# Kernel optimization log

Measured on AMD Instinct MI355X. Metric: run time of the kernel, lower is better.

Reference implementation:

```python
"""Hybrid interleaved decoder trunk: 4 post-norm (DeepNorm) layers.

Layer i uses token mixer (i mod 3): 0 = differential attention, 1 = dilated
sliding-window attention (LongNet-style mixture of dilations), 2 = gated linear
attention (GLA, chunked). Every mixer is causal. Every layer is followed by a
dense squared-ReLU MLP. Positional scheme: ALiBi on all softmax heads.
Residual update: x <- LayerNorm(alpha * x + sublayer(x)).

Inputs : x (BATCH, SEQ, D_MODEL) float32 plus per-layer parameters.
Output : (BATCH, SEQ, D_MODEL) float32.
"""
import math
import jax, jax.numpy as jnp
from jax import lax

D_MODEL = 1024
BATCH = 8
SEQ = 4096
DEPTH = 4

N_MIXERS = 3
DA_HEADS = 8
DA_HEAD_DIM = 64
Q_BLOCK = 128
DIL_GROUPS = ((128, 1), (512, 4), (2048, 16))
DIL_HEADS = 8
DIL_HEAD_DIM = 128
DIL_BLOCK = 128
GLA_HEADS = 4
GLA_DK = D_MODEL // 2
GLA_DV = D_MODEL
GLA_GATE_RANK = 16
GLA_TAU = 16.0
GLA_CHUNK = 64
D_FF = 4 * D_MODEL
ALPHA = (2 * DEPTH) ** 0.25
BETA = (8 * DEPTH) ** -0.25
LN_EPS = 1e-5
RMS_EPS = 1e-6


def layer_norm(x, g, b):
    xf = x.astype(jnp.float32)
    mu = jnp.mean(xf, axis=-1, keepdims=True)
    var = jnp.mean(jnp.square(xf - mu), axis=-1, keepdims=True)
    return ((xf - mu) * lax.rsqrt(var + LN_EPS) * g + b).astype(x.dtype)


def rms_norm(x, g):
    xf = x.astype(jnp.float32)
    return (xf * lax.rsqrt(jnp.mean(xf * xf, axis=-1, keepdims=True) + RMS_EPS) * g).astype(x.dtype)


def alibi_slopes(n_heads):
    return 2.0 ** (-8.0 * jnp.arange(1, n_heads + 1, dtype=jnp.float32) / n_heads)


def diff_lambda_init(layer_idx):
    return 0.8 - 0.6 * math.exp(-0.3 * layer_idx)


def diff_attention(x, w_in, lam_q1, lam_k1, lam_q2, lam_k2, subln_g, w_out, lambda_init):
    B, S, _ = x.shape
    H, d = DA_HEADS, DA_HEAD_DIM
    q, k, v = jnp.split(x @ w_in, 3, axis=-1)
    q = q.reshape(B, S, H, 2, d).transpose(0, 2, 3, 1, 4)
    k = k.reshape(B, S, H, 2, d).transpose(0, 2, 3, 1, 4)
    v = v.reshape(B, S, H, 2 * d).transpose(0, 2, 1, 3)
    lam = (jnp.exp(jnp.sum(lam_q1.astype(jnp.float32) * lam_k1.astype(jnp.float32)))
           - jnp.exp(jnp.sum(lam_q2.astype(jnp.float32) * lam_k2.astype(jnp.float32)))
           + lambda_init)
    slopes = alibi_slopes(H)
    scale = d ** -0.5
    outs = []
    for blk in range(S // Q_BLOCK):
        q0 = blk * Q_BLOCK
        kv_len = q0 + Q_BLOCK
        s = jnp.einsum('bhmqd,bhmkd->bhmqk', q[:, :, :, q0:kv_len],
                       k[:, :, :, :kv_len]).astype(jnp.float32) * scale
        dist = (q0 + jnp.arange(Q_BLOCK))[:, None] - jnp.arange(kv_len)[None, :]
        bias = -slopes[:, None, None] * dist.astype(jnp.float32)
        s = jnp.where(dist >= 0, s + bias[None, :, None], -jnp.inf)
        p = jax.nn.softmax(s, axis=-1)
        a = p[:, :, 0] - lam * p[:, :, 1]
        outs.append(jnp.einsum('bhqk,bhkd->bhqd', a.astype(v.dtype), v[:, :, :kv_len]))
    o = jnp.concatenate(outs, axis=2)
    o = rms_norm(o, subln_g) * (1.0 - lambda_init)
    return o.transpose(0, 2, 1, 3).reshape(B, S, H * 2 * d) @ w_out


def strided_window_attention(q, k, v, window, dil, slopes):
    """q,k,v [B,S,H,dh]. Query t attends to t, t-dil, ..., t-window (causal).
    Keys are gathered by stride: position s = l*dil + r goes to phase r, index l,
    so the dilated window becomes a contiguous band of window/dil keys.
    Returns output [B,S,H,dh] and log softmax denominator [B,S,H]."""
    B, S, H, dh = q.shape
    L = S // dil
    W = window // dil
    BLK = DIL_BLOCK
    nb = -(-L // BLK)
    Lp = nb * BLK

    def to_phase(t):
        t = t.reshape(B, L, dil, H, dh).transpose(0, 2, 3, 1, 4)
        return jnp.pad(t, ((0, 0), (0, 0), (0, 0), (0, Lp - L), (0, 0)))

    def with_prev(t):
        t = jnp.pad(t, ((0, 0), (0, 0), (0, 0), (BLK, 0), (0, 0)))
        prev = t[:, :, :, :Lp].reshape(B, dil, H, nb, BLK, dh)
        cur = t[:, :, :, BLK:].reshape(B, dil, H, nb, BLK, dh)
        return jnp.concatenate([prev, cur], axis=4)

    qb = to_phase(q).reshape(B, dil, H, nb, BLK, dh)
    kb = with_prev(to_phase(k))
    vb = with_prev(to_phase(v))
    s = jnp.einsum('brhnqd,brhnkd->brhnqk', qb, kb).astype(jnp.float32) * (dh ** -0.5)
    qi = jnp.arange(BLK)
    kj = jnp.arange(2 * BLK)
    dist = qi[:, None] + BLK - kj[None, :]
    kpos = jnp.arange(nb)[:, None] * BLK + kj[None, :] - BLK
    valid = ((dist >= 0) & (dist <= W))[None] & (kpos >= 0)[:, None, :]
    bias = -slopes[:, None, None] * (dist * dil).astype(jnp.float32)
    s = jnp.where(valid, s + bias[:, None], -jnp.inf)
    lse = jax.nn.logsumexp(s, axis=-1)
    p = jnp.exp(s - lse[..., None])
    o = jnp.einsum('brhnqk,brhnkd->brhnqd', p.astype(vb.dtype), vb)
    o = o.reshape(B, dil, H, Lp, dh)[:, :, :, :L].transpose(0, 3, 1, 2, 4).reshape(B, S, H, dh)
    lse = lse.reshape(B, dil, H, Lp)[..., :L].transpose(0, 3, 1, 2).reshape(B, S, H)
    return o, lse


def dilated_attention(x, w_in, w_out):
    B, S, _ = x.shape
    H, dh = DIL_HEADS, DIL_HEAD_DIM
    G = len(DIL_GROUPS)
    qkv = (x @ w_in).reshape(B, S, G, 3, H, dh)
    slopes = alibi_slopes(H)
    outs, lses = [], []
    for g, (window, dil) in enumerate(DIL_GROUPS):
        o, lse = strided_window_attention(qkv[:, :, g, 0], qkv[:, :, g, 1], qkv[:, :, g, 2],
                                          window, dil, slopes)
        outs.append(o)
        lses.append(lse)
    wts = jax.nn.softmax(jnp.stack(lses, axis=0), axis=0)
    o = jnp.sum(wts[..., None].astype(x.dtype) * jnp.stack(outs, axis=0), axis=0)
    return o.reshape(B, S, H * dh) @ w_out


def gla_attention(x, w_in, w_gate2, b_gate, gnorm_g, w_out):
    B, S, _ = x.shape
    H, C = GLA_HEADS, GLA_CHUNK
    dk, dv = GLA_DK // H, GLA_DV // H
    nc = S // C
    proj = x @ w_in
    q, k, v, r, g_low = jnp.split(
        proj, [GLA_DK, 2 * GLA_DK, 2 * GLA_DK + GLA_DV, 2 * GLA_DK + 2 * GLA_DV], axis=-1)
    log_a = jax.nn.log_sigmoid((g_low @ w_gate2 + b_gate).astype(jnp.float32)) / GLA_TAU

    def chunked(t, d):
        return t.astype(jnp.float32).reshape(B, nc, C, H, d).transpose(1, 0, 3, 2, 4)

    qc = chunked(q, dk) * (dk ** -0.5)
    kc = chunked(k, dk)
    vc = chunked(v, dv)
    bcum = jnp.cumsum(chunked(log_a, dk), axis=3)
    b_last = bcum[:, :, :, -1:]
    q_dec = qc * jnp.exp(bcum)
    k_intra = kc * jnp.exp(-bcum)
    k_state = kc * jnp.exp(b_last - bcum)
    causal = jnp.tril(jnp.ones((C, C), dtype=bool))
    s = jnp.where(causal, jnp.einsum('nbhqd,nbhkd->nbhqk', q_dec, k_intra), 0.0)
    o_intra = jnp.einsum('nbhqk,nbhkd->nbhqd', s, vc)

    def step(state, inp):
        q_c, k_c, v_c, decay = inp
        o = jnp.einsum('bhqd,bhde->bhqe', q_c, state)
        state = state * decay[:, :, 0, :, None] + jnp.einsum('bhkd,bhke->bhde', k_c, v_c)
        return state, o

    state0 = jnp.zeros((B, H, dk, dv), jnp.float32)
    _, o_inter = lax.scan(step, state0, (q_dec, k_state, vc, jnp.exp(b_last)))
    o = rms_norm(o_intra + o_inter, gnorm_g)
    o = o.transpose(1, 0, 3, 2, 4).reshape(B, S, H * dv).astype(x.dtype)
    o = o * jax.nn.silu(r)
    return o @ w_out


def squared_relu_mlp(x, w1, w2):
    return jnp.square(jax.nn.relu(x @ w1)) @ w2


def setup_inputs(seed: int = 0) -> dict:
    key = jax.random.key(seed)
    keys = iter(jax.random.split(key, 96))

    def dense(fan_in, fan_out, scale=1.0):
        return jax.random.normal(next(keys), (fan_in, fan_out), jnp.float32) * (scale * fan_in ** -0.5)

    def gain(n):
        return 1.0 + 0.02 * jax.random.normal(next(keys), (n,), jnp.float32)

    def small(n, scale=0.02):
        return scale * jax.random.normal(next(keys), (n,), jnp.float32)

    inputs = {"x": jax.random.normal(next(keys), (BATCH, SEQ, D_MODEL), jnp.float32)}
    for i in range(DEPTH):
        p = f"l{i}_"
        kind = i % N_MIXERS
        if kind == 0:
            inputs[p + "w_in"] = dense(D_MODEL, 3 * DA_HEADS * 2 * DA_HEAD_DIM)
            inputs[p + "lam_q1"] = small(DA_HEAD_DIM, 0.1)
            inputs[p + "lam_k1"] = small(DA_HEAD_DIM, 0.1)
            inputs[p + "lam_q2"] = small(DA_HEAD_DIM, 0.1)
            inputs[p + "lam_k2"] = small(DA_HEAD_DIM, 0.1)
            inputs[p + "subln_g"] = gain(2 * DA_HEAD_DIM)
            inputs[p + "w_out"] = dense(DA_HEADS * 2 * DA_HEAD_DIM, D_MODEL, BETA)
        elif kind == 1:
            inputs[p + "w_in"] = dense(D_MODEL, len(DIL_GROUPS) * 3 * DIL_HEADS * DIL_HEAD_DIM)
            inputs[p + "w_out"] = dense(DIL_HEADS * DIL_HEAD_DIM, D_MODEL, BETA)
        else:
            inputs[p + "w_in"] = dense(D_MODEL, 2 * GLA_DK + 2 * GLA_DV + GLA_GATE_RANK)
            inputs[p + "w_gate2"] = dense(GLA_GATE_RANK, GLA_DK)
            inputs[p + "b_gate"] = small(GLA_DK, 0.5)
            inputs[p + "gnorm_g"] = gain(GLA_DV // GLA_HEADS)
            inputs[p + "w_out"] = dense(GLA_DV, D_MODEL, BETA)
        inputs[p + "ln1_g"] = gain(D_MODEL)
        inputs[p + "ln1_b"] = small(D_MODEL)
        inputs[p + "w_ff1"] = dense(D_MODEL, D_FF)
        inputs[p + "w_ff2"] = dense(D_FF, D_MODEL, BETA)
        inputs[p + "ln2_g"] = gain(D_MODEL)
        inputs[p + "ln2_b"] = small(D_MODEL)
    return inputs


def reference(x,
              l0_w_in, l0_lam_q1, l0_lam_k1, l0_lam_q2, l0_lam_k2, l0_subln_g, l0_w_out,
              l0_ln1_g, l0_ln1_b, l0_w_ff1, l0_w_ff2, l0_ln2_g, l0_ln2_b,
              l1_w_in, l1_w_out,
              l1_ln1_g, l1_ln1_b, l1_w_ff1, l1_w_ff2, l1_ln2_g, l1_ln2_b,
              l2_w_in, l2_w_gate2, l2_b_gate, l2_gnorm_g, l2_w_out,
              l2_ln1_g, l2_ln1_b, l2_w_ff1, l2_w_ff2, l2_ln2_g, l2_ln2_b,
              l3_w_in, l3_lam_q1, l3_lam_k1, l3_lam_q2, l3_lam_k2, l3_subln_g, l3_w_out,
              l3_ln1_g, l3_ln1_b, l3_w_ff1, l3_w_ff2, l3_ln2_g, l3_ln2_b):
    layer_params = (
        ((l0_w_in, l0_lam_q1, l0_lam_k1, l0_lam_q2, l0_lam_k2, l0_subln_g, l0_w_out),
         (l0_ln1_g, l0_ln1_b, l0_w_ff1, l0_w_ff2, l0_ln2_g, l0_ln2_b)),
        ((l1_w_in, l1_w_out),
         (l1_ln1_g, l1_ln1_b, l1_w_ff1, l1_w_ff2, l1_ln2_g, l1_ln2_b)),
        ((l2_w_in, l2_w_gate2, l2_b_gate, l2_gnorm_g, l2_w_out),
         (l2_ln1_g, l2_ln1_b, l2_w_ff1, l2_w_ff2, l2_ln2_g, l2_ln2_b)),
        ((l3_w_in, l3_lam_q1, l3_lam_k1, l3_lam_q2, l3_lam_k2, l3_subln_g, l3_w_out),
         (l3_ln1_g, l3_ln1_b, l3_w_ff1, l3_w_ff2, l3_ln2_g, l3_ln2_b)),
    )
    for i in range(DEPTH):
        mix_p, (g1, b1, w1, w2, g2, b2) = layer_params[i]
        kind = i % N_MIXERS
        if kind == 0:
            y = diff_attention(x, *mix_p, lambda_init=diff_lambda_init(i))
        elif kind == 1:
            y = dilated_attention(x, *mix_p)
        else:
            y = gla_attention(x, *mix_p)
        x = layer_norm(ALPHA * x + y, g1, b1)
        x = layer_norm(ALPHA * x + squared_relu_mlp(x, w1, w2), g2, b2)
    return x
```

## Files before the change

kernel.hip:

```cpp
#include <hip/hip_runtime.h>
#include <hip/hip_cooperative_groups.h>
#include <cstdio>
namespace cg = cooperative_groups;

#ifndef MULTI_LAUNCH
#define MULTI_LAUNCH 0
#endif

#define REP_MIXG 1
#define REP_FFN1 1
#define REP_DIL0 1
#define REP_GATE 1
#define REP_SCAN 1
#define REP_DIFF 1
#define REP_PREP 1
#define DI __device__ __forceinline__
#define LAS __attribute__((address_space(3)))
typedef unsigned short bf16_t;
typedef short bf16x8 __attribute__((ext_vector_type(8)));
typedef short s16x4 __attribute__((ext_vector_type(4)));
typedef float f32x2 __attribute__((ext_vector_type(2)));
typedef float f32x4 __attribute__((ext_vector_type(4)));
typedef float f32x16 __attribute__((ext_vector_type(16)));
typedef unsigned u32x2 __attribute__((ext_vector_type(2)));
// ... 11 lines not shown
    const float* in[46];
    float* out;
    unsigned char* ws;
    int ph_lo, ph_hi;
};

DI unsigned pk2(float lo, float hi) { f32x2 f = {lo, hi}; bf2_t v = __builtin_convertvector(f, bf2_t); return __builtin_bit_cast(unsigned, v); }
DI bf16_t f2bf(float x) { return (bf16_t)(pk2(x, 0.f) & 0xffffu); }
DI float bf2f(bf16_t v) { return __uint_as_float(((unsigned)v) << 16); }
DI float wave_sum(float v) {
#pragma unroll
    for (int o = 1; o < 64; o <<= 1) v += __shfl_xor(v, o);
    return v;
}
DI int mk_tid(int wv) { int w = wv; asm volatile("" : "+s"(w)); int l = __builtin_amdgcn_mbcnt_hi(~0u, __builtin_amdgcn_mbcnt_lo(~0u, 0u)); asm volatile("" : "+v"(l)); return w * 64 + l; }
DI size_t opq_off(size_t o) { asm volatile("" : "+s"(o)); return o; }
DI int opaque_bid() { int b = blockIdx.x; asm volatile("" : "+s"(b)); return b; }
DI float fexp2(float x) { return __builtin_amdgcn_exp2f(x); }
DI int crow(int i, int hh) { return (i & 3) + 8 * (i >> 2) + 4 * hh; }
#define MFMA32(a, b, c) __builtin_amdgcn_mfma_f32_32x32x16_bf16((a), (b), (c), 0, 0, 0)
DI bf16x8 cat44(s16x4 lo, s16x4 hi) { return __builtin_shufflevector(lo, hi, 0, 1, 2, 3, 4, 5, 6, 7); }
DI bf16x8 pack8(const f32x16& x, int s) {
    u32x4 w;
    w.x = pk2(x[8 * s + 0], x[8 * s + 1]); w.y = pk2(x[8 * s + 2], x[8 * s + 3]);
    w.z = pk2(x[8 * s + 4], x[8 * s + 5]); w.w = pk2(x[8 * s + 6], x[8 * s + 7]);
    return __builtin_bit_cast(bf16x8, w);
}
DI f32x16 zero16() { f32x16 z; for (int i = 0; i < 16; ++i) z[i] = 0.f; return z; }

constexpr int BM = 256, BK = 64, HALF = 128, HTB = HALF * BK * 2, NXCD = 8, WGM = 8;
DI int lds_byte(int r, int c) { const int st = (r >> 4) * 2 + (c >> 5), rr = r & 15, cc = c & 31, ob = rr * 64 + cc * 2; return st * 1024 + (ob ^ (((ob >> 9) & 1) << 5)); }
// ... 20 lines not shown
        const int row0 = u.pm * BM + wr * 64 + fr; const int col0 = u.pn * BM + wc * 32 + 8 * fq;
#pragma unroll
        for (int ai = 0; ai < 2; ++ai)
#pragma unroll
            for (int m = 0; m < 4; ++m) { bf16_t* rowp = O + (size_t)(row0 + ai * HALF + m * 16) * ldc + col0;
#pragma unroll
                for (int bj = 0; bj < 2; ++bj) { f32x4 v0 = acc[ai][bj][m][0], v1 = acc[ai][bj][m][1];
                    if (ACT == 1) {
#pragma unroll
                        for (int j = 0; j < 4; ++j) { float a = fmaxf(v0[j], 0.f), b = fmaxf(v1[j], 0.f); v0[j] = a * a; v1[j] = b * b; } }
                    u32x4 w; w.x = pk2(v0[0], v0[1]); w.y = pk2(v0[2], v0[3]); w.z = pk2(v1[0], v1[1]); w.w = pk2(v1[2], v1[3]);
                    *(u32x4*)(rowp + bj * HALF) = w; } }
    }
};
struct EpiRes {
    static constexpr bool PERM = false;
    const float* res; float* out; const float* st; const float* lg; const float* lb;
    DI void operator()(const f32x4 (&acc)[2][2][4][2], const Unit& u, int wr, int wc, int fr, int fq) const {
        const int row0 = u.pm * BM + wr * 64 + fr, col0 = u.pn * BM + wc * 32 + 4 * fq;
        if (st) {
            f32x4 gv[2][2], bv[2][2];
#pragma unroll
            for (int bj = 0; bj < 2; ++bj)
#pragma unroll
                for (int n = 0; n < 2; ++n) { gv[bj][n] = *(const f32x4*)(lg + col0 + bj * HALF + n * 16); bv[bj][n] = *(const f32x4*)(lb + col0 + bj * HALF + n * 16); }
#pragma unroll
            for (int ai = 0; ai < 2; ++ai)
#pragma unroll
                for (int m = 0; m < 4; ++m) { const int row = row0 + ai * HALF + m * 16; const size_t ro = (size_t)row * DM + col0;
                    const f32x2 ms = *(const f32x2*)(st + 2 * row);
#pragma unroll
                    for (int bj = 0; bj < 2; ++bj)
#pragma unroll
                        for (int n = 0; n < 2; ++n) { const f32x4 r = *(const f32x4*)(res + ro + bj * HALF + n * 16);
                            const f32x4 x = (r - ms.x) * ms.y * gv[bj][n] + bv[bj][n];
                            *(f32x4*)(out + ro + bj * HALF + n * 16) = x * ALPHA_RES + acc[ai][bj][m][n]; } }
        } else {
#pragma unroll
            for (int ai = 0; ai < 2; ++ai)
#pragma unroll
                for (int m = 0; m < 4; ++m) { const size_t ro = (size_t)(row0 + ai * HALF + m * 16) * DM + col0;
#pragma unroll
                    for (int bj = 0; bj < 2; ++bj)
#pragma unroll
                        for (int n = 0; n < 2; ++n) { const f32x4 r = *(const f32x4*)(res + ro + bj * HALF + n * 16);
                            *(f32x4*)(out + ro + bj * HALF + n * 16) = r * ALPHA_RES + acc[ai][bj][m][n]; } }
        }
    }
};

template <class Epi>
DI void gemm_phase(int wv, LAS unsigned char* lds, const GemmD g, const Epi& E) {
    const int tid = mk_tid(wv), wid = __builtin_amdgcn_readfirstlane(tid >> 6), lane = tid & 63, wr = wid >> 2, wc = wid & 3, fr = lane & 15, fq = lane >> 4;
    const int K = g.K, nt = K / BK;
    const int ldbe = g.ldb * g.dil;
    unsigned voffA[2], voffB[2];
#pragma unroll
    for (int i = 0; i < 2; ++i) { int R, C; stage_rc(tid * 16 + i * 8192, R, C); const int Rb = Epi::PERM ? ((R & ~31) + perm32(R & 31)) : R;
        voffA[i] = (unsigned)(R * g.lda + C) * 2u; voffB[i] = (unsigned)(Rb * ldbe + C) * 2u; }
    const size_t kstep = (size_t)(BK * 2);
    const size_t hstepA = (size_t)HALF * g.lda * 2, hstepB = (size_t)HALF * ldbe * 2;
    const unsigned ldsw = (unsigned)wid * 1024u;
// ... 116 lines not shown
        transpose_item(w2, 4096, 1024, 32, wb_2, scr, r, lane);
    }
}
DI void xconvert(int wv, const float* x, bf16_t* xb) {
    const size_t n8 = (size_t)M_TOK * DM / 8;
    const size_t st_ = (size_t)gridDim.x * 512;
    for (size_t i = (size_t)opaque_bid() * 512 + mk_tid(wv); i < n8; i += 4 * st_) {
        f32x4 a[4], b[4];
#pragma unroll
        for (int u = 0; u < 4; ++u) { const size_t j = (i + u * st_ < n8) ? i + u * st_ : i; a[u] = ((const f32x4*)x)[2 * j]; b[u] = ((const f32x4*)x)[2 * j + 1]; }
#pragma unroll
        for (int u = 0; u < 4; ++u) if (i + u * st_ < n8) { u32x4 w; w.x = pk2(a[u].x, a[u].y); w.y = pk2(a[u].z, a[u].w); w.z = pk2(b[u].x, b[u].y); w.w = pk2(b[u].z, b[u].w);
            ((u32x4*)xb)[i + u * st_] = w; }
    }
}
DI void ln_phase(int wv, const float* x, float* xo, float* st, const float* g, const float* bta, bf16_t* xb) {
    const int tid = mk_tid(wv), wid = tid >> 6, lane = tid & 63; const int bid = opaque_bid();
    f32x4 gv[4], bv[4];
#pragma unroll
    for (int j = 0; j < 4; ++j) { gv[j] = ((const f32x4*)g)[lane + 64 * j]; bv[j] = ((const f32x4*)bta)[lane + 64 * j]; }
    const int nw = gridDim.x * 8;
    constexpr int R = 4;
    for (int row0 = bid * 8 + wid; row0 < M_TOK; row0 += R * nw) {
        f32x4 v[R][4];
#pragma unroll
        for (int r = 0; r < R; ++r) { const int row = (row0 + r * nw < M_TOK) ? row0 + r * nw : row0;
#pragma unroll
            for (int j = 0; j < 4; ++j) v[r][j] = ((const f32x4*)(x + (size_t)row * DM))[lane + 64 * j]; }
#pragma unroll
        for (int r = 0; r < R; ++r) {
            const int row = row0 + r * nw;
            if (row < M_TOK) {
                float s_ = 0.f;
#pragma unroll
                for (int j = 0; j < 4; ++j) s_ += (v[r][j].x + v[r][j].y) + (v[r][j].z + v[r][j].w);
                const float mean = wave_sum(s_) * (1.f / DM); float s2 = 0.f;
#pragma unroll
                for (int j = 0; j < 4; ++j) { v[r][j] = v[r][j] - mean; s2 += (v[r][j].x * v[r][j].x + v[r][j].y * v[r][j].y) + (v[r][j].z * v[r][j].z + v[r][j].w * v[r][j].w); }
                const float rstd = 1.f / sqrtf(wave_sum(s2) * (1.f / DM) + 1e-5f);
                if (lane == 0) *(f32x2*)(st + 2 * row) = (f32x2){mean, rstd};
                u32x2* o8 = (u32x2*)(xb + (size_t)row * DM) + lane;
#pragma unroll
                for (int j = 0; j < 4; ++j) { const f32x4 y = v[r][j] * rstd * gv[j] + bv[j]; if (xo) ((f32x4*)(xo + (size_t)row * DM) + lane)[64 * j] = y; u32x2 w; w.x = pk2(y.x, y.y); w.y = pk2(y.z, y.w); o8[64 * j] = w; }
            }
        }
    }
}

constexpr int DA_KP = 272, DA_VP = 144, DA_KB = 64 * DA_KP, DA_BUF = DA_KB + 128 * DA_VP;
DI void diff_attn_phase(int wv, LAS unsigned char* lds, const bf16_t* qk, const bf16_t* vt, bf16_t* ob, const float* lq1, const float* lk1, const float* lq2, const float* lk2,
                        const float* subg, int layer_idx) {
    const int tid = mk_tid(wv), wid = __builtin_amdgcn_readfirstlane(tid >> 6), lane = tid & 63, rr = lane & 31, hh = lane >> 5; const int bid = opaque_bid();
    const int map = wid >> 2, qsub = wid & 3;
    int li_ = layer_idx; asm volatile("" : "+s"(li_)); const float lambda_init = (li_ == 0) ? 0.2f : 0.5560582041f;
    const float d1 = wave_sum(lq1[lane] * lk1[lane]), d2 = wave_sum(lq2[lane] * lk2[lane]);
    const float lam = expf(d1) - expf(d2) + lambda_init;
    LAS float* xch = (LAS float*)lds;
    const float c1 = 0.125f * LOG2E;
// ... 174 lines not shown
        bf16_t* obrow = ob + qrow * 1024 + head * 128;
        const float f = inv * bw, il = 1.f / lrun;
#pragma unroll
        for (int d = 0; d < 4; ++d)
#pragma unroll
            for (int gq = 0; gq < 4; ++gq) { const int dv0 = d * 32 + 8 * gq + 4 * hh;
                f32x4 o = {O[d][4 * gq] * f, O[d][4 * gq + 1] * f, O[d][4 * gq + 2] * f, O[d][4 * gq + 3] * f};
                if (g > 0) { const f32x4 old = *(const f32x4*)(orow + dv0); o = o + old * a; }
                if (g < 2) *(f32x4*)(orow + dv0) = o;
                else { u32x2 w; w.x = pk2(o.x * il, o.y * il); w.y = pk2(o.z * il, o.w * il); *(u32x2*)(obrow + dv0) = w; } }
        if (g < 2 && hh == 0) { st[0] = mrun; st[1] = lrun; }
    }
}

DI float logsig(float z) { return fminf(z, 0.f) - __logf(1.f + __expf(-fabsf(z))); }
DI void gla_gate_phase(int wv, LAS unsigned char* lds, const float* x, const float* st, const float* lg, const float* lb, const float* w_in, const float* w2, const float* bg, const bf16_t* qk1,
                       bf16_t* qd, bf16_t* ki, bf16_t* kst, float* decay, bf16_t* sbuf) {
    const int tid = mk_tid(wv), wid = tid >> 6, lane = tid & 63, rr = lane & 31, hh = lane >> 5; const int bid = opaque_bid();
    LAS float* wg = (LAS float*)lds;
    LAS float* gl = (LAS float*)(lds + 65536);
#pragma unroll
    for (int i = 0; i < 8; ++i) { const int idx = tid + 512 * i, k = idx >> 2, n4 = (idx & 3) * 4; *(LAS f32x4*)(wg + k * 16 + n4) = *(const f32x4*)(w_in + (size_t)k * 3088 + 3072 + n4); }
    __syncthreads();
    const int c = tid;
    float w2c[16];
#pragma unroll
    for (int j = 0; j < 16; ++j) w2c[j] = w2[j * 512 + c];
    const float bc = bg[c];
    for (int it = bid; it < 512; it += gridDim.x) {
        const int b = it >> 6, ch = it & 63; const size_t T0 = (size_t)b * SEQ + ch * 64;
        for (int tt = 0; tt < 8; tt += 2) {
            const size_t t0 = T0 + wid * 8 + tt;
            const f32x2 ms0 = *(const f32x2*)(st + 2 * t0), ms1 = *(const f32x2*)(st + 2 * (t0 + 1));
            float a0[16], a1[16];
#pragma unroll
            for (int n = 0; n < 16; ++n) { a0[n] = 0.f; a1[n] = 0.f; }
#pragma unroll
            for (int i = 0; i < 16; ++i) { const int k = lane + 64 * i; const float gk_ = lg[k], bk_ = lb[k];
                const float x0 = (x[t0 * DM + k] - ms0.x) * ms0.y * gk_ + bk_, x1 = (x[(t0 + 1) * DM + k] - ms1.x) * ms1.y * gk_ + bk_;
#pragma unroll
                for (int q = 0; q < 4; ++q) { const f32x4 w = *(const LAS f32x4*)(wg + k * 16 + 4 * q);
                    a0[4 * q] += x0 * w.x; a0[4 * q + 1] += x0 * w.y; a0[4 * q + 2] += x0 * w.z; a0[4 * q + 3] += x0 * w.w;
                    a1[4 * q] += x1 * w.x; a1[4 * q + 1] += x1 * w.y; a1[4 * q + 2] += x1 * w.z; a1[4 * q + 3] += x1 * w.w; } }
            float v0 = 0.f, v1 = 0.f;
#pragma unroll
            for (int n = 0; n < 16; ++n) { const float s0 = wave_sum(a0[n]), s1 = wave_sum(a1[n]); v0 = (lane == n) ? s0 : v0; v1 = (lane == n) ? s1 : v1; }
            if (lane < 16) { gl[(wid * 8 + tt) * 16 + lane] = v0; gl[(wid * 8 + tt + 1) * 16 + lane] = v1; }
        }
        __syncthreads();
        bf16_t qa[8], ka[8], qb[8], kb[8];
#define GATE_LOADG(t8, q_, k_) do { _Pragma("unroll") for (int u = 0; u < 8; ++u) { const size_t tok_ = T0 + (t8) + u; q_[u] = qk1[tok_ * 1024 + c]; k_[u] = qk1[tok_ * 1024 + 512 + c]; } } while (0)
        GATE_LOADG(0, qa, ka);
        float cum = 0.f;
#pragma unroll 4
        for (int t = 0; t < 64; ++t) { float z = bc;
#pragma unroll
            for (int q = 0; q < 4; ++q) { const f32x4 gv = *(const LAS f32x4*)(gl + t * 16 + 4 * q); z += gv.x * w2c[4 * q] + gv.y * w2c[4 * q + 1] + gv.z * w2c[4 * q + 2] + gv.w * w2c[4 * q + 3]; }
            cum += logsig(z) * 0.0625f; }
        const float blast = cum;
        decay[((size_t)b * 64 + ch) * 512 + c] = __expf(blast);
        cum = 0.f;
#define GATE_GROUP(t8, q_, k_, nq_, nk_) do { \
            if ((t8) + 8 < 64) GATE_LOADG((t8) + 8, nq_, nk_); \
            float ksv[8]; \
            _Pragma("unroll") for (int u = 0; u < 8; ++u) { const int t = (t8) + u; float z = bc; \
                _Pragma("unroll") for (int q = 0; q < 4; ++q) { const f32x4 gv = *(const LAS f32x4*)(gl + t * 16 + 4 * q); z += gv.x * w2c[4 * q] + gv.y * w2c[4 * q + 1] + gv.z * w2c[4 * q + 2] + gv.w * w2c[4 * q + 3]; } \
                cum += logsig(z) * 0.0625f; \
                const size_t tok = T0 + t; \
                const float qv = bf2f(q_[u]), kv = bf2f(k_[u]); \
                qd[tok * 512 + c] = f2bf(qv * 0.08838834764831845f * __expf(cum)); \
                ki[tok * 512 + c] = f2bf(kv * __expf(-cum)); \
                ksv[u] = kv * __expf(blast - cum); } \
            u32x4 w; w.x = pk2(ksv[0], ksv[1]); w.y = pk2(ksv[2], ksv[3]); w.z = pk2(ksv[4], ksv[5]); w.w = pk2(ksv[6], ksv[7]); \
            *(u32x4*)(kst + ((size_t)b * 512 + c) * SEQ + ch * 64 + (t8)) = w; } while (0)
#pragma nounroll
        for (int t16 = 0; t16 < 64; t16 += 16) { GATE_GROUP(t16, qa, ka, qb, kb); GATE_GROUP(t16 + 8, qb, kb, qa, ka); }
#undef GATE_GROUP
        __syncthreads();
        const int hd = wid >> 1;
#pragma unroll
        for (int u = 0; u < 2; ++u) {
            const int tt2 = (wid & 1) * 2 + u, kt = tt2 >> 1, qt = tt2 & 1;
            f32x16 S = zero16();
            if (!(kt == 1 && qt == 0)) {
#pragma unroll
                for (int ks = 0; ks < 8; ++ks) { const bf16x8 A = *(const bf16x8*)(ki + (T0 + kt * 32 + rr) * 512 + hd * 128 + ks * 16 + hh * 8);
                    const bf16x8 B = *(const bf16x8*)(qd + (T0 + qt * 32 + rr) * 512 + hd * 128 + ks * 16 + hh * 8); S = MFMA32(A, B, S); } }
            const int q = qt * 32 + rr;
            bf16_t* srow = sbuf + (((size_t)b * 4 + hd) * 64 + ch) * 4096 + q * 64 + kt * 32;
#pragma unroll
            for (int gq = 0; gq < 4; ++gq) { const int k0 = 8 * gq + 4 * hh; float v[4];
#pragma unroll
                for (int e = 0; e < 4; ++e) v[e] = (kt * 32 + k0 + e <= q) ? S[4 * gq + e] : 0.f;
                u32x2 w; w.x = pk2(v[0], v[1]); w.y = pk2(v[2], v[3]); *(u32x2*)(srow + k0) = w; }
        }
    }
}
#undef GATE_LOADG
#define SCAN_BAR() do { asm volatile("s_waitcnt lgkmcnt(0)" ::: "memory"); __builtin_amdgcn_s_barrier(); asm volatile("" ::: "memory"); } while (0)
DI void gla_scan_phase(int wv, LAS unsigned char* lds, const bf16_t* qd, const bf16_t* kst, const bf16_t* sbuf, const bf16_t* vt, const float* decay, float* obuf) {
    const int tid = mk_tid(wv), wid = __builtin_amdgcn_readfirstlane(tid >> 6), lane = tid & 63, rr = lane & 31, hh = lane >> 5; const int bid = opaque_bid();
    LAS float* red = (LAS float*)lds;
    for (int task = bid; task < 256; task += gridDim.x) {
        const int dvs = task & 7, hd = (task >> 3) & 3, b = task >> 5;
        const bf16_t* vrow = vt + (size_t)(hd * 256 + dvs * 32) * M_TOK + (size_t)b * SEQ; const unsigned lv = (unsigned)(rr * M_TOK + 8 * hh);
        if (wid < 4) {
            const int kb = wid;
            f32x16 St = zero16();
            const bf16_t* krow = kst + ((size_t)b * 512 + hd * 128 + kb * 32) * SEQ; const unsigned lk = (unsigned)(rr * SEQ + 8 * hh);
            const bf16_t* qp0 = qd + (size_t)b * SEQ * 512 + hd * 128 + kb * 32; const unsigned lq = (unsigned)(rr * 512 + 4 * hh);
            const float* dp0 = decay + (size_t)b * 64 * 512 + hd * 128 + kb * 32; const unsigned ld_ = (unsigned)(4 * hh);
            const int qt = wid >> 1;
            bf16x8 vA[4], kA[4], qB[4]; f32x4 dc[4];
// ... 76 lines not shown
            for (int i = 0; i < 4; ++i) {
                const f32x4 x = v[u][i];
                const float ss = wave_sum((x.x * x.x + x.y * x.y) + (x.z * x.z + x.w * x.w));
                const float rn = 1.f / sqrtf(ss * (1.f / 256.f) + 1e-6f);
                const u32x2 r_ = rw[u][i];
                const float r0 = __uint_as_float(r_.x << 16), r1 = __uint_as_float(r_.x & 0xffff0000u), r2 = __uint_as_float(r_.y << 16), r3 = __uint_as_float(r_.y & 0xffff0000u);
                const float s0 = r0 / (1.f + expf(-r0)), s1 = r1 / (1.f + expf(-r1)), s2 = r2 / (1.f + expf(-r2)), s3 = r3 / (1.f + expf(-r3));
                u32x2 w; w.x = pk2(x.x * rn * g4.x * s0, x.y * rn * g4.y * s1); w.y = pk2(x.z * rn * g4.z * s2, x.w * rn * g4.w * s3);
                ((u32x2*)(ob + (size_t)row * 1024))[lane + 64 * i] = w;
            } } }
    }
}

DI unsigned xcc_id() { return (unsigned)__builtin_amdgcn_s_getreg((3 << 11) | 20) & 0xFu; }
DI void grid_barrier(int wv, unsigned* bar_, unsigned k, LAS unsigned* stash) {
    unsigned* bar = bar_ + opq_off(0);
    asm volatile("s_waitcnt vmcnt(0) lgkmcnt(0)" ::: "memory");
    __syncthreads();
    if (mk_tid(wv) == 0) {
        const unsigned xcc = xcc_id(), nx = stash[0], nxcc = stash[1];
        const unsigned old = __hip_atomic_fetch_add(bar + 64 * (17 + xcc), 1u, __ATOMIC_RELAXED, __HIP_MEMORY_SCOPE_AGENT);
        if (old == k * nx - 1u) {
            __builtin_amdgcn_fence(__ATOMIC_RELEASE, "agent");
            asm volatile("s_waitcnt vmcnt(0)" ::: "memory");
            const unsigned old2 = __hip_atomic_fetch_add(bar + 64 * 33, 1u, __ATOMIC_RELAXED, __HIP_MEMORY_SCOPE_AGENT);
            if (old2 == k * nxcc - 1u) __hip_atomic_store(bar + 64 * 34, k, __ATOMIC_RELAXED, __HIP_MEMORY_SCOPE_AGENT);
        }
        while (__hip_atomic_load(bar + 64 * 34, __ATOMIC_RELAXED, __HIP_MEMORY_SCOPE_AGENT) < k) __builtin_amdgcn_s_sleep(2);
        __builtin_amdgcn_fence(__ATOMIC_ACQUIRE, "agent");
        asm volatile("s_waitcnt vmcnt(0)" ::: "memory");
    }
    __syncthreads();
}

__global__ void __launch_bounds__(512) mega(Params p) {
    extern __shared__ __attribute__((aligned(16))) unsigned char shm[];
    LAS unsigned char* lds = (LAS unsigned char*)shm;
    cg::grid_group grid = cg::this_grid();
    const int wv = __builtin_amdgcn_readfirstlane((int)threadIdx.x >> 6);
    int ph = 0; unsigned nbar = 0;
    LAS unsigned* stash = (LAS unsigned*)(lds + LDS_PHASE_BYTES);
#define xb ((bf16_t*)(p.ws + opq_off(XB_OFF)))
#define wb ((bf16_t*)(p.ws + opq_off(WB_OFF)))
#define scr (p.ws + opq_off(SCR_OFF))
#define barctr ((unsigned*)(p.ws + opq_off(BAR_OFF)))
#define STT ((float*)(p.ws + opq_off(BAR_OFF + 65536)))
    float* X = p.out;
    if (mk_tid(wv) == 0) __hip_atomic_fetch_add(barctr + 64 * (1 + xcc_id()), 1u, __ATOMIC_RELAXED, __HIP_MEMORY_SCOPE_AGENT);
#define PH_BEGIN if (ph >= p.ph_lo && ph < p.ph_hi) {
#define PH_END   if (ph + 1 < p.ph_hi) { if (ph == p.ph_lo) { grid.sync(); \
        if (mk_tid(wv) == 0) { unsigned nx_ = __hip_atomic_load(barctr + 64 * (1 + xcc_id()), __ATOMIC_RELAXED, __HIP_MEMORY_SCOPE_AGENT), nxcc_ = 0; \
            for (int x_ = 0; x_ < 16; ++x_) nxcc_ += __hip_atomic_load(barctr + 64 * (1 + x_), __ATOMIC_RELAXED, __HIP_MEMORY_SCOPE_AGENT) != 0u ? 1u : 0u; \
            stash[0] = nx_; stash[1] = nxcc_; } } \
        else { ++nbar; grid_barrier(wv, barctr, nbar, stash); } } } ++ph;
    PH_BEGIN
        xconvert(wv, p.in[0], xb);
        wprep_layer(wv, lds, p, 0, wb);
    PH_END
#pragma nounroll
    for (int layer = 0; layer < 4; ++layer) {
        const int kind = layer % 3, ib = layer_base(layer), wo = wout_idx(layer);
// ... 29 lines not shown
                        d.Bt = xb; d.ldb = 1024; d.nN = 128; d.dil = dil; d.L = 4096 / dil; E.O = VT; E.ldc = M_TOK;
                    }
                    gemm_phase(wv, lds, d, E);
                }
            PH_END
            if (kind == 0) {
                PH_BEGIN
                    for (int rep = 0; rep < REP_DIFF; ++rep) diff_attn_phase(wv, lds, QK, VT, OB, p.in[ib + 1], p.in[ib + 2], p.in[ib + 3], p.in[ib + 4], p.in[ib + 5], layer);
                PH_END
            } else if (kind == 1) {
                PH_BEGIN
                    for (int rep = 0; rep < (g == 0 ? REP_DIL0 : 1); ++rep) { if (rep) __syncthreads(); dil_attn_phase(wv, QK, VT, OACC, STATS, OB, g, dil); }
                PH_END
            } else {
                PH_BEGIN
                    for (int rep = 0; rep < REP_GATE; ++rep) { if (rep) __syncthreads(); gla_gate_phase(wv, lds, X, STT, p.in[wout_idx(layer - 1) + 5], p.in[wout_idx(layer - 1) + 6], p.in[ib], p.in[ib + 1], p.in[ib + 2], QK, QD, KI, KST, DEC, SB); }
                PH_END
                PH_BEGIN
                    for (int rep = 0; rep < REP_SCAN; ++rep) gla_scan_phase(wv, lds, QD, KST, SB, VT, DEC, OBUF);
                PH_END
                PH_BEGIN
                    gla_finish_phase(wv, OBUF, RB, p.in[ib + 3], OB);
                PH_END
            }
        }
#pragma nounroll
        for (int sub = 0; sub < 2; ++sub) {
            if (sub == 1) {
                PH_BEGIN
                    GemmD d; EpiBf16<1> E;
                    d.A = xb; d.lda = 1024; d.Bt = wb_1; d.ldb = 1024; d.K = 1024; d.nM = 128; d.nN = 16; d.dil = 1; d.L = 4096; E.O = H; E.ldc = 4096;
#pragma nounroll
                    for (int rep = 0; rep < REP_FFN1; ++rep) gemm_phase(wv, lds, d, E);
                PH_END
            }
            PH_BEGIN
                GemmD d; EpiRes E;
                d.A = sub == 0 ? OB : H; d.lda = sub == 0 ? 1024 : 4096; d.Bt = sub == 0 ? wb_out : wb_2; d.ldb = d.lda; d.K = d.lda; d.nM = 128; d.nN = 4; d.dil = 1; d.L = 4096;
                E.res = (layer == 0 && sub == 0) ? p.in[0] : X; E.out = X;
                E.st = (layer == 0 && sub == 0) ? nullptr : STT;
                { const int wl = sub == 0 ? wout_idx(layer > 0 ? layer - 1 : 0) + 5 : wo + 1; E.lg = p.in[wl]; E.lb = p.in[wl + 1]; }
                gemm_phase(wv, lds, d, E);
            PH_END
            PH_BEGIN
                ln_phase(wv, X, (layer == 3 && sub == 1) ? X : nullptr, STT, p.in[wo + 1 + 4 * sub], p.in[wo + 2 + 4 * sub], xb);
                if (sub == 1 && layer < 3) for (int rep = 0; rep < REP_PREP; ++rep) { if (rep) __syncthreads(); wprep_layer(wv, lds, p, layer + 1, wb); }
            PH_END
        }
    }
}

#undef xb
#undef wb
#undef scr
#undef barctr
#undef STT
extern "C" void kernel_launch(void* const* d_in, const int* in_sizes, int n_in, void* d_out, int out_size, void* d_ws, size_t ws_size, hipStream_t stream) {
    static int grid = 0;
    if (grid == 0) {
        if (n_in != 46 || ws_size < WS_NEED) { fprintf(stderr, "kernel_launch: unexpected n_in %d or ws_size %zu\n", n_in, ws_size); grid = -1; return; }
// ... 24 lines not shown
```

Before: 6.762 ms.

## Keep residual stream in bf16 and drop deferred LayerNorm stats path

The residual epilogue now reads the bf16 normalized activations (xb) as the residual and writes a bf16 pre-norm sum to scratch, instead of re-applying a deferred LayerNorm from float32 X plus stored mean/rstd. The LN phase reads that bf16 buffer and writes float X only where it is needed (layers 1 and 3). The GLA gate phase now reads already-normalized X directly, and the software-pipelined qk prefetch in the gate loop is removed. This cuts float32 residual traffic and per-element normalization work, but lowers residual precision to bf16 and could shift numerics.

```diff
diff --git a/kernel.hip b/kernel.hip
--- a/kernel.hip
+++ b/kernel.hip
@@ -49,7 +49,7 @@
     return v;
 }
 DI int mk_tid(int wv) { int w = wv; asm volatile("" : "+s"(w)); int l = __builtin_amdgcn_mbcnt_hi(~0u, __builtin_amdgcn_mbcnt_lo(~0u, 0u)); asm volatile("" : "+v"(l)); return w * 64 + l; }
-DI size_t opq_off(size_t o) { asm volatile("" : "+s"(o)); return o; }
+DI unsigned char* opq(unsigned char* p) { asm volatile("" : "+s"(p)); return p; }
 DI int opaque_bid() { int b = blockIdx.x; asm volatile("" : "+s"(b)); return b; }
 DI float fexp2(float x) { return __builtin_amdgcn_exp2f(x); }
 DI int crow(int i, int hh) { return (i & 3) + 8 * (i >> 2) + 4 * hh; }
@@ -100,38 +100,23 @@
     }
 };
 struct EpiRes {
-    static constexpr bool PERM = false;
-    const float* res; float* out; const float* st; const float* lg; const float* lb;
+    static constexpr bool PERM = true;
+    const bf16_t* res; bf16_t* out;
     DI void operator()(const f32x4 (&acc)[2][2][4][2], const Unit& u, int wr, int wc, int fr, int fq) const {
-        const int row0 = u.pm * BM + wr * 64 + fr, col0 = u.pn * BM + wc * 32 + 4 * fq;
-        if (st) {
-            f32x4 gv[2][2], bv[2][2];
-#pragma unroll
-            for (int bj = 0; bj < 2; ++bj)
-#pragma unroll
-                for (int n = 0; n < 2; ++n) { gv[bj][n] = *(const f32x4*)(lg + col0 + bj * HALF + n * 16); bv[bj][n] = *(const f32x4*)(lb + col0 + bj * HALF + n * 16); }
-#pragma unroll
-            for (int ai = 0; ai < 2; ++ai)
-#pragma unroll
-                for (int m = 0; m < 4; ++m) { const int row = row0 + ai * HALF + m * 16; const size_t ro = (size_t)row * DM + col0;
-                    const f32x2 ms = *(const f32x2*)(st + 2 * row);
-#pragma unroll
-                    for (int bj = 0; bj < 2; ++bj)
-#pragma unroll
-                        for (int n = 0; n < 2; ++n) { const f32x4 r = *(const f32x4*)(res + ro + bj * HALF + n * 16);
-                            const f32x4 x = (r - ms.x) * ms.y * gv[bj][n] + bv[bj][n];
-                            *(f32x4*)(out + ro + bj * HALF + n * 16) = x * ALPHA_RES + acc[ai][bj][m][n]; } }
-        } else {
-#pragma unroll
-            for (int ai = 0; ai < 2; ++ai)
-#pragma unroll
-                for (int m = 0; m < 4; ++m) { const size_t ro = (size_t)(row0 + ai * HALF + m * 16) * DM + col0;
-#pragma unroll
-                    for (int bj = 0; bj < 2; ++bj)
-#pragma unroll
-                        for (int n = 0; n < 2; ++n) { const f32x4 r = *(const f32x4*)(res + ro + bj * HALF + n * 16);
-                            *(f32x4*)(out + ro + bj * HALF + n * 16) = r * ALPHA_RES + acc[ai][bj][m][n]; } }
-        }
+        const int row0 = u.pm * BM + wr * 64 + fr, col0 = u.pn * BM + wc * 32 + 8 * fq;
+#pragma unroll
+        for (int ai = 0; ai < 2; ++ai)
+#pragma unroll
+            for (int m = 0; m < 4; ++m) { const size_t ro = (size_t)(row0 + ai * HALF + m * 16) * DM + col0;
+#pragma unroll
+                for (int bj = 0; bj < 2; ++bj) { const u32x4 r = *(const u32x4*)(res + ro + bj * HALF);
+                    const f32x4 v0 = acc[ai][bj][m][0], v1 = acc[ai][bj][m][1];
+                    u32x4 w;
+                    w.x = pk2(__uint_as_float(r.x << 16) * ALPHA_RES + v0[0], __uint_as_float(r.x & 0xffff0000u) * ALPHA_RES + v0[1]);
+                    w.y = pk2(__uint_as_float(r.y << 16) * ALPHA_RES + v0[2], __uint_as_float(r.y & 0xffff0000u) * ALPHA_RES + v0[3]);
+                    w.z = pk2(__uint_as_float(r.z << 16) * ALPHA_RES + v1[0], __uint_as_float(r.z & 0xffff0000u) * ALPHA_RES + v1[1]);
+                    w.w = pk2(__uint_as_float(r.w << 16) * ALPHA_RES + v1[2], __uint_as_float(r.w & 0xffff0000u) * ALPHA_RES + v1[3]);
+                    *(u32x4*)(out + ro + bj * HALF) = w; } }
     }
 };
 
@@ -278,34 +263,41 @@
             ((u32x4*)xb)[i + u * st_] = w; }
     }
 }
-DI void ln_phase(int wv, const float* x, float* xo, float* st, const float* g, const float* bta, bf16_t* xb) {
+DI void ln_phase(int wv, const bf16_t* y, float* xo, const float* g, const float* bta, bf16_t* xb) {
     const int tid = mk_tid(wv), wid = tid >> 6, lane = tid & 63; const int bid = opaque_bid();
     f32x4 gv[4], bv[4];
 #pragma unroll
-    for (int j = 0; j < 4; ++j) { gv[j] = ((const f32x4*)g)[lane + 64 * j]; bv[j] = ((const f32x4*)bta)[lane + 64 * j]; }
+    for (int j = 0; j < 2; ++j) { gv[2 * j] = *(const f32x4*)(g + j * 512 + lane * 8); gv[2 * j + 1] = *(const f32x4*)(g + j * 512 + lane * 8 + 4);
+                                  bv[2 * j] = *(const f32x4*)(bta + j * 512 + lane * 8); bv[2 * j + 1] = *(const f32x4*)(bta + j * 512 + lane * 8 + 4); }
     const int nw = gridDim.x * 8;
     constexpr int R = 4;
     for (int row0 = bid * 8 + wid; row0 < M_TOK; row0 += R * nw) {
-        f32x4 v[R][4];
+        u32x4 raw[R][2];
 #pragma unroll
         for (int r = 0; r < R; ++r) { const int row = (row0 + r * nw < M_TOK) ? row0 + r * nw : row0;
 #pragma unroll
-            for (int j = 0; j < 4; ++j) v[r][j] = ((const f32x4*)(x + (size_t)row * DM))[lane + 64 * j]; }
+            for (int j = 0; j < 2; ++j) raw[r][j] = *(const u32x4*)(y + (size_t)row * DM + j * 512 + lane * 8); }
 #pragma unroll
         for (int r = 0; r < R; ++r) {
             const int row = row0 + r * nw;
             if (row < M_TOK) {
+                f32x4 v[4];
+#pragma unroll
+                for (int j = 0; j < 2; ++j) { const u32x4 q = raw[r][j];
+                    v[2 * j] = (f32x4){__uint_as_float(q.x << 16), __uint_as_float(q.x & 0xffff0000u), __uint_as_float(q.y << 16), __uint_as_float(q.y & 0xffff0000u)};
+                    v[2 * j + 1] = (f32x4){__uint_as_float(q.z << 16), __uint_as_float(q.z & 0xffff0000u), __uint_as_float(q.w << 16), __uint_as_float(q.w & 0xffff0000u)}; }
                 float s_ = 0.f;
 #pragma unroll
-                for (int j = 0; j < 4; ++j) s_ += (v[r][j].x + v[r][j].y) + (v[r][j].z + v[r][j].w);
+                for (int j = 0; j < 4; ++j) s_ += (v[j].x + v[j].y) + (v[j].z + v[j].w);
                 const float mean = wave_sum(s_) * (1.f / DM); float s2 = 0.f;
 #pragma unroll
-                for (int j = 0; j < 4; ++j) { v[r][j] = v[r][j] - mean; s2 += (v[r][j].x * v[r][j].x + v[r][j].y * v[r][j].y) + (v[r][j].z * v[r][j].z + v[r][j].w * v[r][j].w); }
+                for (int j = 0; j < 4; ++j) { v[j] = v[j] - mean; s2 += (v[j].x * v[j].x + v[j].y * v[j].y) + (v[j].z * v[j].z + v[j].w * v[j].w); }
                 const float rstd = 1.f / sqrtf(wave_sum(s2) * (1.f / DM) + 1e-5f);
-                if (lane == 0) *(f32x2*)(st + 2 * row) = (f32x2){mean, rstd};
-                u32x2* o8 = (u32x2*)(xb + (size_t)row * DM) + lane;
-#pragma unroll
-                for (int j = 0; j < 4; ++j) { const f32x4 y = v[r][j] * rstd * gv[j] + bv[j]; if (xo) ((f32x4*)(xo + (size_t)row * DM) + lane)[64 * j] = y; u32x2 w; w.x = pk2(y.x, y.y); w.y = pk2(y.z, y.w); o8[64 * j] = w; }
+#pragma unroll
+                for (int j = 0; j < 2; ++j) { const f32x4 y0 = v[2 * j] * rstd * gv[2 * j] + bv[2 * j], y1 = v[2 * j + 1] * rstd * gv[2 * j + 1] + bv[2 * j + 1];
+                    if (xo) { *(f32x4*)(xo + (size_t)row * DM + j * 512 + lane * 8) = y0; *(f32x4*)(xo + (size_t)row * DM + j * 512 + lane * 8 + 4) = y1; }
+                    u32x4 w; w.x = pk2(y0.x, y0.y); w.y = pk2(y0.z, y0.w); w.z = pk2(y1.x, y1.y); w.w = pk2(y1.z, y1.w);
+                    *(u32x4*)(xb + (size_t)row * DM + j * 512 + lane * 8) = w; }
             }
         }
     }
@@ -510,7 +502,7 @@
 }
 
 DI float logsig(float z) { return fminf(z, 0.f) - __logf(1.f + __expf(-fabsf(z))); }
-DI void gla_gate_phase(int wv, LAS unsigned char* lds, const float* x, const float* st, const float* lg, const float* lb, const float* w_in, const float* w2, const float* bg, const bf16_t* qk1,
+DI void gla_gate_phase(int wv, LAS unsigned char* lds, const float* x, const float* w_in, const float* w2, const float* bg, const bf16_t* qk1,
                        bf16_t* qd, bf16_t* ki, bf16_t* kst, float* decay, bf16_t* sbuf) {
     const int tid = mk_tid(wv), wid = tid >> 6, lane = tid & 63, rr = lane & 31, hh = lane >> 5; const int bid = opaque_bid();
     LAS float* wg = (LAS float*)lds;
@@ -527,13 +519,11 @@
         const int b = it >> 6, ch = it & 63; const size_t T0 = (size_t)b * SEQ + ch * 64;
         for (int tt = 0; tt < 8; tt += 2) {
             const size_t t0 = T0 + wid * 8 + tt;
-            const f32x2 ms0 = *(const f32x2*)(st + 2 * t0), ms1 = *(const f32x2*)(st + 2 * (t0 + 1));
             float a0[16], a1[16];
 #pragma unroll
             for (int n = 0; n < 16; ++n) { a0[n] = 0.f; a1[n] = 0.f; }
 #pragma unroll
-            for (int i = 0; i < 16; ++i) { const int k = lane + 64 * i; const float gk_ = lg[k], bk_ = lb[k];
-                const float x0 = (x[t0 * DM + k] - ms0.x) * ms0.y * gk_ + bk_, x1 = (x[(t0 + 1) * DM + k] - ms1.x) * ms1.y * gk_ + bk_;
+            for (int i = 0; i < 16; ++i) { const int k = lane + 64 * i; const float x0 = x[t0 * DM + k], x1 = x[(t0 + 1) * DM + k];
 #pragma unroll
                 for (int q = 0; q < 4; ++q) { const f32x4 w = *(const LAS f32x4*)(wg + k * 16 + 4 * q);
                     a0[4 * q] += x0 * w.x; a0[4 * q + 1] += x0 * w.y; a0[4 * q + 2] += x0 * w.z; a0[4 * q + 3] += x0 * w.w;
@@ -544,9 +534,6 @@
             if (lane < 16) { gl[(wid * 8 + tt) * 16 + lane] = v0; gl[(wid * 8 + tt + 1) * 16 + lane] = v1; }
         }
         __syncthreads();
-        bf16_t qa[8], ka[8], qb[8], kb[8];
-#define GATE_LOADG(t8, q_, k_) do { _Pragma("unroll") for (int u = 0; u < 8; ++u) { const size_t tok_ = T0 + (t8) + u; q_[u] = qk1[tok_ * 1024 + c]; k_[u] = qk1[tok_ * 1024 + 512 + c]; } } while (0)
-        GATE_LOADG(0, qa, ka);
         float cum = 0.f;
 #pragma unroll 4
         for (int t = 0; t < 64; ++t) { float z = bc;
@@ -556,22 +543,21 @@
         const float blast = cum;
         decay[((size_t)b * 64 + ch) * 512 + c] = __expf(blast);
         cum = 0.f;
-#define GATE_GROUP(t8, q_, k_, nq_, nk_) do { \
-            if ((t8) + 8 < 64) GATE_LOADG((t8) + 8, nq_, nk_); \
-            float ksv[8]; \
-            _Pragma("unroll") for (int u = 0; u < 8; ++u) { const int t = (t8) + u; float z = bc; \
-                _Pragma("unroll") for (int q = 0; q < 4; ++q) { const f32x4 gv = *(const LAS f32x4*)(gl + t * 16 + 4 * q); z += gv.x * w2c[4 * q] + gv.y * w2c[4 * q + 1] + gv.z * w2c[4 * q + 2] + gv.w * w2c[4 * q + 3]; } \
-                cum += logsig(z) * 0.0625f; \
-                const size_t tok = T0 + t; \
-                const float qv = bf2f(q_[u]), kv = bf2f(k_[u]); \
-                qd[tok * 512 + c] = f2bf(qv * 0.08838834764831845f * __expf(cum)); \
-                ki[tok * 512 + c] = f2bf(kv * __expf(-cum)); \
-                ksv[u] = kv * __expf(blast - cum); } \
-            u32x4 w; w.x = pk2(ksv[0], ksv[1]); w.y = pk2(ksv[2], ksv[3]); w.z = pk2(ksv[4], ksv[5]); w.w = pk2(ksv[6], ksv[7]); \
-            *(u32x4*)(kst + ((size_t)b * 512 + c) * SEQ + ch * 64 + (t8)) = w; } while (0)
-#pragma nounroll
-        for (int t16 = 0; t16 < 64; t16 += 16) { GATE_GROUP(t16, qa, ka, qb, kb); GATE_GROUP(t16 + 8, qb, kb, qa, ka); }
-#undef GATE_GROUP
+        for (int t8 = 0; t8 < 64; t8 += 8) {
+            float ksv[8];
+#pragma unroll
+            for (int u = 0; u < 8; ++u) { const int t = t8 + u; float z = bc;
+#pragma unroll
+                for (int q = 0; q < 4; ++q) { const f32x4 gv = *(const LAS f32x4*)(gl + t * 16 + 4 * q); z += gv.x * w2c[4 * q] + gv.y * w2c[4 * q + 1] + gv.z * w2c[4 * q + 2] + gv.w * w2c[4 * q + 3]; }
+                cum += logsig(z) * 0.0625f;
+                const size_t tok = T0 + t;
+                const float qv = bf2f(qk1[tok * 1024 + c]), kv = bf2f(qk1[tok * 1024 + 512 + c]);
+                qd[tok * 512 + c] = f2bf(qv * 0.08838834764831845f * __expf(cum));
+                ki[tok * 512 + c] = f2bf(kv * __expf(-cum));
+                ksv[u] = kv * __expf(blast - cum); }
+            u32x4 w; w.x = pk2(ksv[0], ksv[1]); w.y = pk2(ksv[2], ksv[3]); w.z = pk2(ksv[4], ksv[5]); w.w = pk2(ksv[6], ksv[7]);
+            *(u32x4*)(kst + ((size_t)b * 512 + c) * SEQ + ch * 64 + t8) = w;
+        }
         __syncthreads();
         const int hd = wid >> 1;
 #pragma unroll
@@ -592,7 +578,6 @@
         }
     }
 }
-#undef GATE_LOADG
 #define SCAN_BAR() do { asm volatile("s_waitcnt lgkmcnt(0)" ::: "memory"); __builtin_amdgcn_s_barrier(); asm volatile("" ::: "memory"); } while (0)
 DI void gla_scan_phase(int wv, LAS unsigned char* lds, const bf16_t* qd, const bf16_t* kst, const bf16_t* sbuf, const bf16_t* vt, const float* decay, float* obuf) {
     const int tid = mk_tid(wv), wid = __builtin_amdgcn_readfirstlane(tid >> 6), lane = tid & 63, rr = lane & 31, hh = lane >> 5; const int bid = opaque_bid();
@@ -699,7 +684,7 @@
 
 DI unsigned xcc_id() { return (unsigned)__builtin_amdgcn_s_getreg((3 << 11) | 20) & 0xFu; }
 DI void grid_barrier(int wv, unsigned* bar_, unsigned k, LAS unsigned* stash) {
-    unsigned* bar = bar_ + opq_off(0);
+    unsigned* bar = (unsigned*)opq((unsigned char*)bar_);
     asm volatile("s_waitcnt vmcnt(0) lgkmcnt(0)" ::: "memory");
     __syncthreads();
     if (mk_tid(wv) == 0) {
@@ -725,11 +710,11 @@
     const int wv = __builtin_amdgcn_readfirstlane((int)threadIdx.x >> 6);
     int ph = 0; unsigned nbar = 0;
     LAS unsigned* stash = (LAS unsigned*)(lds + LDS_PHASE_BYTES);
-#define xb ((bf16_t*)(p.ws + opq_off(XB_OFF)))
-#define wb ((bf16_t*)(p.ws + opq_off(WB_OFF)))
-#define scr (p.ws + opq_off(SCR_OFF))
-#define barctr ((unsigned*)(p.ws + opq_off(BAR_OFF)))
-#define STT ((float*)(p.ws + opq_off(BAR_OFF + 65536)))
+#define xb ((bf16_t*)(opq(p.ws) + XB_OFF))
+#define wb ((bf16_t*)(opq(p.ws) + WB_OFF))
+#define scr (opq(p.ws) + SCR_OFF)
+#define barctr ((unsigned*)(opq(p.ws) + BAR_OFF))
+#define STT ((float*)(opq(p.ws) + BAR_OFF + 65536))
     float* X = p.out;
     if (mk_tid(wv) == 0) __hip_atomic_fetch_add(barctr + 64 * (1 + xcc_id()), 1u, __ATOMIC_RELAXED, __HIP_MEMORY_SCOPE_AGENT);
 #define PH_BEGIN if (ph >= p.ph_lo && ph < p.ph_hi) {
@@ -789,7 +774,7 @@
                 PH_END
             } else {
                 PH_BEGIN
-                    for (int rep = 0; rep < REP_GATE; ++rep) { if (rep) __syncthreads(); gla_gate_phase(wv, lds, X, STT, p.in[wout_idx(layer - 1) + 5], p.in[wout_idx(layer - 1) + 6], p.in[ib], p.in[ib + 1], p.in[ib + 2], QK, QD, KI, KST, DEC, SB); }
+                    for (int rep = 0; rep < REP_GATE; ++rep) { if (rep) __syncthreads(); gla_gate_phase(wv, lds, X, p.in[ib], p.in[ib + 1], p.in[ib + 2], QK, QD, KI, KST, DEC, SB); }
                 PH_END
                 PH_BEGIN
                     for (int rep = 0; rep < REP_SCAN; ++rep) gla_scan_phase(wv, lds, QD, KST, SB, VT, DEC, OBUF);
@@ -812,13 +797,11 @@
             PH_BEGIN
                 GemmD d; EpiRes E;
                 d.A = sub == 0 ? OB : H; d.lda = sub == 0 ? 1024 : 4096; d.Bt = sub == 0 ? wb_out : wb_2; d.ldb = d.lda; d.K = d.lda; d.nM = 128; d.nN = 4; d.dil = 1; d.L = 4096;
-                E.res = (layer == 0 && sub == 0) ? p.in[0] : X; E.out = X;
-                E.st = (layer == 0 && sub == 0) ? nullptr : STT;
-                { const int wl = sub == 0 ? wout_idx(layer > 0 ? layer - 1 : 0) + 5 : wo + 1; E.lg = p.in[wl]; E.lb = p.in[wl + 1]; }
+                E.res = xb; E.out = (bf16_t*)(scr + 256 * MiB);
                 gemm_phase(wv, lds, d, E);
             PH_END
             PH_BEGIN
-                ln_phase(wv, X, (layer == 3 && sub == 1) ? X : nullptr, STT, p.in[wo + 1 + 4 * sub], p.in[wo + 2 + 4 * sub], xb);
+                ln_phase(wv, (const bf16_t*)(scr + 256 * MiB), ((layer == 3 || layer == 1) && sub == 1) ? X : nullptr, p.in[wo + 1 + 4 * sub], p.in[wo + 2 + 4 * sub], xb);
                 if (sub == 1 && layer < 3) for (int rep = 0; rep < REP_PREP; ++rep) { if (rep) __syncthreads(); wprep_layer(wv, lds, p, layer + 1, wb); }
             PH_END
         }
```

New measurement: 6.608 ms. 1.02x faster.
